# Kernel tuning notes

Measured on AMD Instinct MI355X. Metric: run time of the kernel, lower is better.

Reference implementation:

```python
"""One inference step of a 2-layer hybrid streaming encoder trunk, run for two request groups that share one set of weights.

Layer pattern: even layers = forgetting attention (FoX, 8 heads) || multi-scale causal pooling mixer (4 channel groups) as parallel head groups behind one combined input projection and one output projection; odd layers = stick-breaking attention (16 heads). Every layer is followed by a squared-ReLU MLP. Each sub-layer: RMSNorm -> adaLN shift/scale from c -> sub-layer -> gated residual add. One final RMSNorm.

Inputs:
  x_prompt (BATCH, SEQ, D_MODEL)          first SEQ frames of BATCH new streams (positions 0..SEQ-1)
  x_sample (DEC_BATCH, DEC_SEQ, D_MODEL)  next frames of DEC_BATCH running streams (positions PAST_LEN..)
  c_prompt (BATCH, D_MODEL), c_sample (DEC_BATCH, D_MODEL)  per-sequence conditioning vectors
  cache_fox_k, cache_fox_v (N_AB, DEC_BATCH, PAST_LEN, H_A, DH)   FoX K/V rows
  cache_fox_logf (N_AB, DEC_BATCH, PAST_LEN, H_A)                 FoX per-row log forget values
  state_pool (N_AB, DEC_BATCH, POOL_HIST, B_WIDTH)                last 15 pooling-input rows
  cache_sb_k, cache_sb_v (N_C, DEC_BATCH, PAST_LEN, H_C, DH)      stick-breaking K/V rows
  followed by the weights.
Returns the tuple
  (y_prompt (BATCH, SEQ, D_MODEL), y_sample (DEC_BATCH, DEC_SEQ, D_MODEL),
   fox_k_p, fox_v_p (N_AB, BATCH, SEQ, H_A, DH), fox_logf_p (N_AB, BATCH, SEQ, H_A),
   pool_p (N_AB, BATCH, POOL_HIST, B_WIDTH), sb_k_p, sb_v_p (N_C, BATCH, SEQ, H_C, DH),
   fox_k_s, fox_v_s (N_AB, DEC_BATCH, DEC_SEQ, H_A, DH), fox_logf_s (N_AB, DEC_BATCH, DEC_SEQ, H_A),
   pool_s (N_AB, DEC_BATCH, POOL_HIST, B_WIDTH), sb_k_s, sb_v_s (N_C, DEC_BATCH, DEC_SEQ, H_C, DH)).
"""
import jax, jax.numpy as jnp
from jax import lax

D_MODEL = 1024
BATCH = 2
SEQ = 8192
DEPTH = 2
DEC_BATCH = 16
DEC_SEQ = 16
PAST_LEN = 4096

Q_BLOCK = 128
DH = 64
H_A = 8
A_WIDTH = H_A * DH
B_WIDTH = D_MODEL - A_WIDTH
POOL_WINDOWS = (2, 4, 8, 16)
N_POOL_GROUPS = len(POOL_WINDOWS)
POOL_GC = B_WIDTH // N_POOL_GROUPS
POOL_HIST = max(POOL_WINDOWS) - 1
H_C = D_MODEL // DH
D_FF = 4 * D_MODEL
N_AB = (DEPTH + 1) // 2
N_C = DEPTH // 2
AB_IN = 3 * A_WIDTH + H_A + B_WIDTH
EPS = 1e-6


def _rmsnorm(x, g):
    xf = x.astype(jnp.float32)
    y = xf * lax.rsqrt(jnp.mean(xf * xf, axis=-1, keepdims=True) + EPS)
    return (y * g.astype(jnp.float32)).astype(x.dtype)


def _sq_relu_mlp(h, w_up, w_down):
    return jnp.square(jax.nn.relu(h @ w_up)) @ w_down


def _fox_attend(q, fq, q_pos, k, v, fk, k_pos):
    s = jnp.einsum("bqhd,bkhd->bhqk", q, k).astype(jnp.float32) * (DH ** -0.5)
    s = s + jnp.swapaxes(fq, 1, 2)[..., :, None] - jnp.swapaxes(fk, 1, 2)[..., None, :]
    mask = k_pos[None, :] <= q_pos[:, None]
    p = jax.nn.softmax(jnp.where(mask, s, -jnp.inf), axis=-1)
    return jnp.einsum("bhqk,bkhd->bqhd", p.astype(v.dtype), v)


def _sb_attend(q, q_pos, k, v, k_pos):
    z = jnp.einsum("bqhd,bkhd->bhqk", q, k).astype(jnp.float32) * (DH ** -0.5)
    valid = k_pos[None, :] < q_pos[:, None]
    log1m = jnp.where(valid, jax.nn.log_sigmoid(-z), 0.0)
    later = lax.cumsum(log1m, axis=3, reverse=True) - log1m
    a = jnp.where(valid, jnp.exp(jax.nn.log_sigmoid(z) + later), 0.0)
    return jnp.einsum("bhqk,bkhd->bqhd", a.astype(v.dtype), v)


def _query_blocks(attend, q_side, q_pos, kv_side):
    b, l = q_side[0].shape[:2]
    nb = l // Q_BLOCK
    qs = tuple(jnp.moveaxis(a.reshape((b, nb, Q_BLOCK) + a.shape[2:]), 1, 0) for a in q_side)
    ps = q_pos.reshape(nb, Q_BLOCK)
    out = lax.map(lambda blk: attend(*blk[0], blk[1], *kv_side), (qs, ps))
    return jnp.moveaxis(out, 0, 1).reshape((b, l) + out.shape[3:])


def _multiscale_pool(u, u_hist, p0):
    b, l, _ = u.shape
    u_ext = jnp.concatenate([u_hist.astype(u.dtype), u], axis=1)
    csum = jnp.cumsum(u_ext.astype(jnp.float32), axis=1)
    csum = jnp.concatenate([jnp.zeros((b, 1, B_WIDTH), jnp.float32), csum], axis=1)
    end = csum[:, POOL_HIST + 1:POOL_HIST + 1 + l]
    pos = p0 + jnp.arange(l)
    means = []
    for g, w in enumerate(POOL_WINDOWS):
        sl = slice(g * POOL_GC, (g + 1) * POOL_GC)
        start = csum[:, POOL_HIST + 1 - w:POOL_HIST + 1 - w + l, sl]
        cnt = jnp.minimum(pos + 1, w).astype(jnp.float32)[None, :, None]
        means.append((end[..., sl] - start) / cnt)
    pooled = jnp.concatenate(means, axis=-1) - u.astype(jnp.float32)
    return pooled.astype(u.dtype), u_ext[:, -POOL_HIST:]


def _ab_mixer(h, w_in, b_f, w_pool, pool_scale, w_out, past):
    b, l, _ = h.shape
    proj = h @ w_in
    q, k, v, f_logit, u = jnp.split(proj, [A_WIDTH, 2 * A_WIDTH, 3 * A_WIDTH, 3 * A_WIDTH + H_A], axis=-1)
    q = q.reshape(b, l, H_A, DH)
    k = k.reshape(b, l, H_A, DH)
    v = v.reshape(b, l, H_A, DH)
    logf = jax.nn.log_sigmoid((f_logit + b_f).astype(jnp.float32))
    if past is None:
        p0 = 0
        fcum = jnp.cumsum(logf, axis=1)
        pos = jnp.arange(l)
        a_out = _query_blocks(_fox_attend, (q, fcum), pos, (k, v, fcum, pos))
        u_hist = jnp.zeros((b, POOL_HIST, B_WIDTH), u.dtype)
    else:
        pk, pv, plogf, u_hist = past
        p0 = pk.shape[1]
        k_all = jnp.concatenate([pk.astype(k.dtype), k], axis=1)
        v_all = jnp.concatenate([pv.astype(v.dtype), v], axis=1)
        fcum = jnp.cumsum(jnp.concatenate([plogf.astype(jnp.float32), logf], axis=1), axis=1)
        k_pos = jnp.arange(p0 + l)
        q_pos = p0 + jnp.arange(l)
        a_out = _fox_attend(q, fcum[:, p0:], q_pos, k_all, v_all, fcum, k_pos)
    pooled, new_rows = _multiscale_pool(u, u_hist, p0)
    pooled = jnp.einsum("blgc,gce->blge", pooled.reshape(b, l, N_POOL_GROUPS, POOL_GC), w_pool)
    pooled = pooled.reshape(b, l, B_WIDTH) * pool_scale
    y = jnp.concatenate([a_out.reshape(b, l, A_WIDTH), pooled], axis=-1) @ w_out
    return y, (k, v, logf, new_rows)


def _sb_mixer(h, w_in, w_out, past):
    b, l, _ = h.shape
    q, k, v = jnp.split(h @ w_in, 3, axis=-1)
    q = q.reshape(b, l, H_C, DH)
    k = k.reshape(b, l, H_C, DH)
    v = v.reshape(b, l, H_C, DH)
    if past is None:
        pos = jnp.arange(l)
        out = _query_blocks(_sb_attend, (q,), pos, (k, v, pos))
    else:
        pk, pv = past
        p0 = pk.shape[1]
        k_all = jnp.concatenate([pk.astype(k.dtype), k], axis=1)
        v_all = jnp.concatenate([pv.astype(v.dtype), v], axis=1)
        out = _sb_attend(q, p0 + jnp.arange(l), k_all, v_all, jnp.arange(p0 + l))
    return out.reshape(b, l, D_MODEL) @ w_out, (k, v)


def _trunk(x, c, past, w_ada, b_ada, norm_g, w_in_ab, b_forget, w_pool, pool_scale,
           w_out_ab, w_in_sb, w_out_sb, w_up, w_down, final_g):
    fk_l, fv_l, fl_l, pool_l, sk_l, sv_l = [], [], [], [], [], []
    cond = jax.nn.silu(c)
    for i in range(DEPTH):
        j = i // 2
        mod = cond @ w_ada[i] + b_ada[i]
        sh1, sc1, g1, sh2, sc2, g2 = (m[:, None, :] for m in jnp.split(mod, 6, axis=-1))
        h = _rmsnorm(x, norm_g[i, 0]) * (1 + sc1) + sh1
        if i % 2 == 0:
            lp = None if past is None else (past[0][j], past[1][j], past[2][j], past[3][j])
            y, (k, v, lf, rows) = _ab_mixer(h, w_in_ab[j], b_forget[j], w_pool[j], pool_scale[j], w_out_ab[j], lp)
            fk_l.append(k)
            fv_l.append(v)
            fl_l.append(lf)
            pool_l.append(rows)
        else:
            lp = None if past is None else (past[4][j], past[5][j])
            y, (k, v) = _sb_mixer(h, w_in_sb[j], w_out_sb[j], lp)
            sk_l.append(k)
            sv_l.append(v)
        x = x + g1 * y
        h = _rmsnorm(x, norm_g[i, 1]) * (1 + sc2) + sh2
        x = x + g2 * _sq_relu_mlp(h, w_up[i], w_down[i])
    states = (jnp.stack(fk_l), jnp.stack(fv_l), jnp.stack(fl_l), jnp.stack(pool_l), jnp.stack(sk_l), jnp.stack(sv_l))
    return _rmsnorm(x, final_g), states


def setup_inputs(seed: int = 0) -> dict:
    key = jax.random.key(seed)
    ks = jax.random.split(key, 24)

    def nrm(k, shape, scale):
        return jax.random.normal(k, shape, jnp.float32) * scale

    return {
        "x_prompt": nrm(ks[0], (BATCH, SEQ, D_MODEL), 1.0),
        "x_sample": nrm(ks[1], (DEC_BATCH, DEC_SEQ, D_MODEL), 1.0),
        "c_prompt": nrm(ks[2], (BATCH, D_MODEL), 1.0),
        "c_sample": nrm(ks[3], (DEC_BATCH, D_MODEL), 1.0),
        "cache_fox_k": nrm(ks[4], (N_AB, DEC_BATCH, PAST_LEN, H_A, DH), 1.0),
        "cache_fox_v": nrm(ks[5], (N_AB, DEC_BATCH, PAST_LEN, H_A, DH), 1.0),
        "cache_fox_logf": jax.nn.log_sigmoid(2.0 + nrm(ks[6], (N_AB, DEC_BATCH, PAST_LEN, H_A), 1.0)),
        "state_pool": nrm(ks[7], (N_AB, DEC_BATCH, POOL_HIST, B_WIDTH), 1.0),
        "cache_sb_k": nrm(ks[8], (N_C, DEC_BATCH, PAST_LEN, H_C, DH), 1.0),
        "cache_sb_v": nrm(ks[9], (N_C, DEC_BATCH, PAST_LEN, H_C, DH), 1.0),
        "w_ada": nrm(ks[10], (DEPTH, D_MODEL, 6 * D_MODEL), 0.5 * D_MODEL ** -0.5),
        "b_ada": nrm(ks[11], (DEPTH, 6 * D_MODEL), 0.02),
        "norm_g": 1.0 + nrm(ks[12], (DEPTH, 2, D_MODEL), 0.1),
        "w_in_ab": nrm(ks[13], (N_AB, D_MODEL, AB_IN), D_MODEL ** -0.5),
        "b_forget": 2.0 + nrm(ks[14], (N_AB, H_A), 0.5),
        "w_pool": nrm(ks[15], (N_AB, N_POOL_GROUPS, POOL_GC, POOL_GC), POOL_GC ** -0.5),
        "pool_scale": 1.0 + nrm(ks[16], (N_AB, B_WIDTH), 0.1),
        "w_out_ab": nrm(ks[17], (N_AB, D_MODEL, D_MODEL), D_MODEL ** -0.5),
        "w_in_sb": nrm(ks[18], (N_C, D_MODEL, 3 * D_MODEL), D_MODEL ** -0.5),
        "w_out_sb": nrm(ks[19], (N_C, D_MODEL, D_MODEL), D_MODEL ** -0.5),
        "w_up": nrm(ks[20], (DEPTH, D_MODEL, D_FF), D_MODEL ** -0.5),
        "w_down": nrm(ks[21], (DEPTH, D_FF, D_MODEL), D_FF ** -0.5),
        "final_g": 1.0 + nrm(ks[22], (D_MODEL,), 0.1),
    }


def reference(x_prompt, x_sample, c_prompt, c_sample, cache_fox_k, cache_fox_v, cache_fox_logf,
              state_pool, cache_sb_k, cache_sb_v, w_ada, b_ada, norm_g, w_in_ab, b_forget, w_pool,
              pool_scale, w_out_ab, w_in_sb, w_out_sb, w_up, w_down, final_g):
    y_prompt, (fk_p, fv_p, fl_p, pool_p, sk_p, sv_p) = _trunk(
        x_prompt, c_prompt, None, w_ada, b_ada, norm_g, w_in_ab, b_forget, w_pool, pool_scale,
        w_out_ab, w_in_sb, w_out_sb, w_up, w_down, final_g)
    past = (cache_fox_k, cache_fox_v, cache_fox_logf, state_pool, cache_sb_k, cache_sb_v)
    y_sample, (fk_s, fv_s, fl_s, pool_s, sk_s, sv_s) = _trunk(
        x_sample, c_sample, past, w_ada, b_ada, norm_g, w_in_ab, b_forget, w_pool, pool_scale,
        w_out_ab, w_in_sb, w_out_sb, w_up, w_down, final_g)
    return (y_prompt, y_sample, fk_p, fv_p, fl_p, pool_p, sk_p, sv_p, fk_s, fv_s, fl_s, pool_s, sk_s, sv_s)
```

## Files before the change

kernel.hip:

```cpp
#include <hip/hip_runtime.h>
#include <hip/hip_cooperative_groups.h>
#include <cstdio>
#include <cstdint>
namespace cg = cooperative_groups;
__device__ __forceinline__ int tid_l() { int t = threadIdx.x; asm volatile("" : "+v"(t)); return t; }
namespace pg8 {
#define PG8_LAS __attribute__((address_space(3)))
typedef unsigned short bf16_t;
typedef short bf16x8 __attribute__((ext_vector_type(8)));
typedef float f32x4 __attribute__((ext_vector_type(4)));
typedef unsigned u32x4 __attribute__((ext_vector_type(4)));
constexpr int BM = 256, BK = 64, HALF = 128, HTB = HALF * BK * 2  , STAGE_BYTES = 8 * HTB, NXCD = 8, WGM = 8;

__host__ __device__ __forceinline__ int lds_byte(int r, int c) { const int st = (r >> 4) * 2 + (c >> 5), rr = r & 15, cc = c & 31, ob = rr * 64 + cc * 2; return st * 1024 + (ob ^ (((ob >> 9) & 1) << 5)); }
__host__ __device__ __forceinline__ void stage_rc(int b, int& R, int& C) { const int st = b / 1024, sb = b % 1024, swz = sb ^ (((sb >> 9) & 1) << 5); R = (st >> 1) * 16 + swz / 64; C = (st & 1) * 32 + (swz % 64) / 2; }
__host__ __device__ __forceinline__ int perm32(int rho) { const int n = rho >> 4, i = rho & 15; return 8 * (i >> 2) + 4 * n + (i & 3); }

struct Unit { int pm, pn; };
struct Gemm { const bf16_t* A; const bf16_t* Bt; int M, N, K; };

struct StaticOrder {
    int nM, nN, nwg, G, c;
    __host__ __device__ void init(int M, int N, int G_, int c_) { nM = M / BM; nN = N / BM; nwg = nM * nN; G = G_; c = c_; }
    __host__ __device__ bool next(int i, Unit& u) const {
// ... 283 lines not shown
                        if (t < TP) p.fl_p[(size_t)t * 8 + lane] = lf; else p.fl_s[(size_t)(t - TP) * 8 + lane] = lf; }
                }
            }
        }
    }
}
DI void final_norm_phase(const Params& p) {
    const int tid = tid_l(), lane = tid & 63, wave = tid >> 6;
    const int gw = blockIdx.x * NWV + wave, NGW = gridDim.x * NWV;
    for (int t0 = gw; t0 < TT; t0 += 4 * NGW) {
        f32x4 v[4][4];
#pragma unroll
        for (int r = 0; r < 4; ++r) { const int t = t0 + r * NGW; const int tc = t < TT ? t : t0; const float* xr = p.X + (size_t)tc * 1024;
#pragma unroll
            for (int j = 0; j < 4; ++j) v[r][j] = *(const f32x4*)(xr + 4 * lane + 256 * j); }
#pragma unroll
        for (int r = 0; r < 4; ++r) { const int t = t0 + r * NGW;
            if (t < TT) {
                float* yr = t < TP ? p.y_p + (size_t)t * 1024 : p.y_s + (size_t)(t - TP) * 1024;
                float ss = 0.f;
#pragma unroll
                for (int j = 0; j < 4; ++j) ss += (v[r][j][0] * v[r][j][0] + v[r][j][1] * v[r][j][1]) + (v[r][j][2] * v[r][j][2] + v[r][j][3] * v[r][j][3]);
                const float rstd = 1.0f / sqrtf(wave_sum(ss) * (1.0f / 1024.0f) + 1e-6f);
#pragma unroll
                for (int j = 0; j < 4; ++j) { const int col = 4 * lane + 256 * j; const f32x4 g = *(const f32x4*)(p.final_g + col); f32x4 y;
#pragma unroll
                    for (int e = 0; e < 4; ++e) y[e] = v[r][j][e] * rstd * g[e];
                    *(f32x4*)(yr + col) = y; }
            }
        }
    }
}

struct EmitQkvAB { bf16_t *Q, *Kp, *Vp; float *U, *fk_p, *fv_p, *fk_s, *fv_s;
    DI void emit(int t, int c, f32x4 v) const {
        if (c < 512) { st_bf4(Q + (size_t)t * 512 + c, v * (0.125f * LOG2E)); }
        else if (c < 1024) { const int cc = c - 512; if (t < TP) { st_bf4(Kp + (size_t)t * 512 + cc, v); *(f32x4*)(fk_p + (size_t)t * 512 + cc) = v; } else *(f32x4*)(fk_s + (size_t)(t - TP) * 512 + cc) = v; }
        else if (c < 1536) { const int cc = c - 1024; if (t < TP) { st_bf4(Vp + (size_t)t * 512 + cc, v); *(f32x4*)(fv_p + (size_t)t * 512 + cc) = v; } else *(f32x4*)(fv_s + (size_t)(t - TP) * 512 + cc) = v; }
        else { *(f32x4*)(U + (size_t)t * 512 + (c - 1536)) = v; }
    } };
struct EmitQkvSB { bf16_t *Q, *Kp, *Vp; float *sk_p, *sv_p, *sk_s, *sv_s;
    DI void emit(int t, int c, f32x4 v) const {
        if (c < 1024) { st_bf4(Q + (size_t)t * 1024 + c, v * (0.125f * LOG2E)); }
        else if (c < 2048) { const int cc = c - 1024; if (t < TP) { st_bf4(Kp + (size_t)t * 1024 + cc, v); *(f32x4*)(sk_p + (size_t)t * 1024 + cc) = v; } else *(f32x4*)(sk_s + (size_t)(t - TP) * 1024 + cc) = v; }
        else { const int cc = c - 2048; if (t < TP) { st_bf4(Vp + (size_t)t * 1024 + cc, v); *(f32x4*)(sv_p + (size_t)t * 1024 + cc) = v; } else *(f32x4*)(sv_s + (size_t)(t - TP) * 1024 + cc) = v; }
    } };
struct EmitRes { const float* xin_p; const float* xin_s; const float* modg; float* X;
    DI void emit(int t, int c, f32x4 v) const {
        const float* xr = t < TP ? xin_p + (size_t)t * 1024 : xin_s + (size_t)(t - TP) * 1024;
        const f32x4 x = *(const f32x4*)(xr + c), g = *(const f32x4*)(modg + (size_t)seq_of(t) * 6144 + c);
        *(f32x4*)(X + (size_t)t * 1024 + c) = x + g * v;
    } };
struct EmitUp { bf16_t* H;
    DI void emit(int t, int c, f32x4 v) const { f32x4 r;
#pragma unroll
        for (int e = 0; e < 4; ++e) { const float a = fmaxf(v[e], 0.f); r[e] = a * a; }
        st_bf4(H + (size_t)t * 4096 + c, r); } };

template <class F> struct EpiEmit {
    static constexpr bool PERM = false, AFTER_DRAIN = false;
    F f;
    DI void operator()(const pg8::f32x4 (&acc)[2][2][4][2], const pg8::Unit& u, int wr, int wc, int fr, int fq) const {
        const int row0 = u.pm * 256 + wr * 64 + fr, col0 = u.pn * 256 + wc * 32 + 4 * fq;
#pragma unroll
        for (int ai = 0; ai < 2; ++ai)
#pragma unroll
            for (int m = 0; m < 4; ++m)
#pragma unroll
                for (int bj = 0; bj < 2; ++bj)
#pragma unroll
                    for (int n = 0; n < 2; ++n) f.emit(row0 + ai * 128 + m * 16, col0 + bj * 128 + n * 16, acc[ai][bj][m][n]);
    }
};

template <class F, int KS>
DI void skinny_gemm(LAS unsigned char* lds, const bf16_t* A, const bf16_t* Bt, int N, int K, const F& f) {
    const int tid = tid_l(), lane = tid & 63, wave = tid >> 6, fr = lane & 15, fq = lane >> 4;
    constexpr int WPB = 8 / KS;
    const int wsub = wave % WPB, kh = wave / WPB, Kh = K / KS;
    LAS f32x4* red = (LAS f32x4*)lds;
    for (int item0 = blockIdx.x * WPB; item0 < N; item0 += gridDim.x * WPB) {
        const int item = item0 + wsub, rb = item & 15, cb = item >> 4;
        const bf16_t* ap = A + (size_t)(rb * 16 + fr) * K + kh * Kh + 8 * fq;
        const bf16_t* bp = Bt + (size_t)(cb * 16 + fr) * K + kh * Kh + 8 * fq;
        f32x4 acc = {0.f, 0.f, 0.f, 0.f};
        for (int ks = 0; ks < Kh; ks += 512) {
            bf16x8 a[16], b[16];
#pragma unroll
            for (int i = 0; i < 16; ++i) { a[i] = *(const bf16x8*)(ap + ks + 32 * i); b[i] = *(const bf16x8*)(bp + ks + 32 * i); }
#pragma unroll
            for (int i = 0; i < 16; ++i) acc = __builtin_amdgcn_mfma_f32_16x16x32_bf16(b[i], a[i], acc, 0, 0, 0);
        }
        if (KS == 2) { if (kh == 1) red[wsub * 64 + lane] = acc; __syncthreads(); if (kh == 0) acc = acc + red[wsub * 64 + lane]; }
        if (kh == 0) f.emit(TP + rb * 16 + fr, cb * 16 + 4 * fq, acc);
        if (KS == 2) __syncthreads();
    }
}

struct EpiUpPerm {
    static constexpr bool PERM = true, AFTER_DRAIN = false;
    bf16_t* H;
    DI void operator()(const pg8::f32x4 (&acc)[2][2][4][2], const pg8::Unit& u, int wr, int wc, int fr, int fq) const {
        const int row0 = u.pm * 256 + wr * 64 + fr, col0 = u.pn * 256 + wc * 32 + 8 * fq;
#pragma unroll
        for (int ai = 0; ai < 2; ++ai)
#pragma unroll
            for (int m = 0; m < 4; ++m) { bf16_t* rp = H + (size_t)(row0 + ai * 128 + m * 16) * 4096 + col0;
#pragma unroll
                for (int bj = 0; bj < 2; ++bj) { f32x4 a = acc[ai][bj][m][0], b = acc[ai][bj][m][1];
#pragma unroll
                    for (int e = 0; e < 4; ++e) { const float x = fmaxf(a[e], 0.f), y = fmaxf(b[e], 0.f); a[e] = x * x; b[e] = y * y; }
                    u32x4 w; w.x = cvtpk(a[0], a[1]); w.y = cvtpk(a[2], a[3]); w.z = cvtpk(b[0], b[1]); w.w = cvtpk(b[2], b[3]);
                    *(u32x4*)(rp + bj * 128) = w; } }
    }
};
DI void gemm_up(LAS unsigned char* lds, const bf16_t* A, const bf16_t* Bt, bf16_t* H) {
    { pg8::Gemm g{A, Bt, TP, 4096, 1024}; pg8::StaticOrder S; S.init(TP, 4096, (int)gridDim.x, (int)blockIdx.x);
      EpiUpPerm E{H};
      pg8::gemm_phase<EpiUpPerm, pg8::StaticOrder, true, true>(lds, g, S, E); }
    __syncthreads();
    EmitUp f{H};
    skinny_gemm<EmitUp, 1>(lds, A + (size_t)TP * 1024, Bt, 4096, 1024, f);
}

template <class F>
DI void gemm_all(LAS unsigned char* lds, const bf16_t* A, const bf16_t* Bt, int N, int K, const F& f) {
    { pg8::Gemm g{A, Bt, TP, N, K}; pg8::StaticOrder S; S.init(TP, N, (int)gridDim.x, (int)blockIdx.x);
      EpiEmit<F> E{f};
      pg8::gemm_phase<EpiEmit<F>, pg8::StaticOrder, true, true>(lds, g, S, E); }
    __syncthreads();
    if (K > 1024) skinny_gemm<F, 2>(lds, A + (size_t)TP * K, Bt, N, K, f); else skinny_gemm<F, 1>(lds, A + (size_t)TP * K, Bt, N, K, f);
}

template <int PER>
DI void scan_item(LAS unsigned char* lds, const float* src_a, int na, const float* src_b, int ntot, int stride, float* dst, int ndst) {
    const int tid = tid_l(), lane = tid & 63, wave = tid >> 6;
    LAS float* wt = (LAS float*)lds;
    float v[PER]; float tot = 0.f;
#pragma unroll
    for (int i = 0; i < PER; ++i) { const int pos = tid * PER + i; float x = 0.f; if (pos < na) x = src_a[(size_t)pos * stride]; else if (pos < ntot) x = src_b[(size_t)(pos - na) * stride]; tot += x; v[i] = tot; }
    float inc = tot;
#pragma unroll
    for (int o = 1; o < 64; o <<= 1) { const float t = __shfl_up(inc, o); if (lane >= o) inc += t; }
    __syncthreads();
    if (lane == 63) wt[wave] = inc;
    __syncthreads();
    float base = 0.f, total = 0.f;
#pragma unroll
    for (int w = 0; w < 8; ++w) { if (w < wave) base += wt[w]; total += wt[w]; }
    const float ex = base + inc - tot;
#pragma unroll
    for (int i = 0; i < PER; ++i) { const int pos = tid * PER + i; if (pos < ntot) dst[pos] = ex + v[i]; else if (pos < ndst) dst[pos] = total; }
}
DI float wave_max(float v) {
#pragma unroll
    for (int o = 1; o < 64; o <<= 1) v = fmaxf(v, __shfl_xor(v, o));
    return v;
}
template <bool SAMPLE>
DI void kn_item(const Params& p, LAS unsigned char* lds, int b, int h) {
    const int tid = tid_l(), lane = tid & 63, wave = tid >> 6;
    LAS float* knl = (LAS float*)(lds + 1024);
    constexpr int NT = SAMPLE ? 65 : 128;
    for (int tile = wave; tile < NT; tile += 8) {
        float ss = 0.f;
        if (!SAMPLE) { const u32x4* kp = (const u32x4*)(p.Kp + (size_t)(b * SEQ + 64 * tile + lane) * 512 + h * 64);
#pragma unroll
            for (int i = 0; i < 8; ++i) { const u32x4 w = kp[i];
#pragma unroll
                for (int e = 0; e < 4; ++e) { const float lo = __uint_as_float(w[e] << 16), hi = __uint_as_float(w[e] & 0xffff0000u); ss += lo * lo + hi * hi; } }
        } else { const float* kp = nullptr;
            if (tile < 64) kp = p.cfk + ((size_t)(b * PAST + 64 * tile + lane) * 8 + h) * 64; else if (lane < 16) kp = p.fk_s + ((size_t)(b * 16 + lane) * 8 + h) * 64;
            if (kp) {
#pragma unroll
                for (int i = 0; i < 16; ++i) { const f32x4 w = *(const f32x4*)(kp + 4 * i); ss += (w[0] * w[0] + w[1] * w[1]) + (w[2] * w[2] + w[3] * w[3]); } }
        }
        const float n = wave_max(sqrtf(ss));
        if (lane == 0) knl[tile] = n;
    }
    __syncthreads();
    if (tid < NT) { float m = 0.f; for (int i = 0; i <= tid; ++i) m = fmaxf(m, knl[i]); (SAMPLE ? p.KNs + (b * 8 + h) * 80 : p.KNp + (b * 8 + h) * 128)[tid] = m; }
    __syncthreads();
}
DI void phase3(const Params& p, LAS unsigned char* lds) {
    const int tid = tid_l();
    for (int it = blockIdx.x; it < 144; it += gridDim.x) {
        if (it < 16) { scan_item<16>(lds, p.fl_p + (size_t)(it >> 3) * SEQ * 8 + (it & 7), SEQ, nullptr, SEQ, 8, p.Fp + (size_t)it * SEQ, SEQ); kn_item<false>(p, lds, it >> 3, it & 7); }
        else { const int bh = it - 16, b = bh >> 3, h = bh & 7;
            scan_item<9>(lds, p.cfl + (size_t)b * PAST * 8 + h, PAST, p.fl_s + (size_t)b * 16 * 8 + h, PAST + 16, 8, p.Fs + (size_t)bh * LPAD, LPAD); kn_item<true>(p, lds, b, h); }
    }
    for (int i = blockIdx.x * NTHR + tid; i < TT * 128; i += gridDim.x * NTHR) {
        const int t = i >> 7, c = (i & 127) * 4, g = c >> 7, w = 2 << g;
        const f32x4 u = *(const f32x4*)(p.U + (size_t)t * 512 + c);
        f32x4 sum = u; float cnt;
        if (t < TP) { const int pos = t & (SEQ - 1); const int nw = pos + 1 < w ? pos + 1 : w; cnt = (float)nw;
            for (int k = 1; k < nw; ++k) sum += *(const f32x4*)(p.U + (size_t)(t - k) * 512 + c);
            if (pos >= SEQ - 15) *(f32x4*)(p.pool_p + ((size_t)(t >> 13) * 15 + (pos - (SEQ - 15))) * 512 + c) = u;
        } else { const int b = (t - TP) >> 4, loc = (t - TP) & 15; cnt = (float)w;
            for (int k = 1; k < w; ++k) { const int li = loc - k; sum += li >= 0 ? *(const f32x4*)(p.U + (size_t)(t - k) * 512 + c) : *(const f32x4*)(p.spool + ((size_t)b * 15 + 15 + li) * 512 + c); }
            if (loc >= 1) *(f32x4*)(p.pool_s + ((size_t)b * 15 + loc - 1) * 512 + c) = u;
        }
        f32x4 r;
#pragma unroll
        for (int e = 0; e < 4; ++e) r[e] = sum[e] / cnt - u[e];
        st_bf4(p.CAT + (size_t)t * 1024 + 512 + c, r);
    }
}

constexpr int AKS = 9216;
constexpr int ABUF = 2 * AKS + 272;
#define MFMA32(a, b, c) __builtin_amdgcn_mfma_f32_32x32x16_bf16((a), (b), (c), 0, 0, 0)
DI float max3f(float a, float b, float c) { float r; asm("v_max3_f32 %0, %1, %2, %3" : "=v"(r) : "v"(a), "v"(b), "v"(c)); return r; }
DI bf16x8 pack8(const f32x16& s, int base) { u32x4 w; w.x = cvtpk(s[base], s[base + 1]); w.y = cvtpk(s[base + 2], s[base + 3]); w.z = cvtpk(s[base + 4], s[base + 5]); w.w = cvtpk(s[base + 6], s[base + 7]); return __builtin_bit_cast(bf16x8, w); }
#define TR4(O) "ds_read_b64_tr_b16 %" #O ", %16 offset:"
#define TR16(v, addr) asm volatile( \
    "ds_read_b64_tr_b16 %0, %16\n\tds_read_b64_tr_b16 %1, %16 offset:64\n\tds_read_b64_tr_b16 %2, %16 offset:576\n\tds_read_b64_tr_b16 %3, %16 offset:640\n\t" \
    "ds_read_b64_tr_b16 %4, %16 offset:1152\n\tds_read_b64_tr_b16 %5, %16 offset:1216\n\tds_read_b64_tr_b16 %6, %16 offset:1728\n\tds_read_b64_tr_b16 %7, %16 offset:1792\n\t" \
    "ds_read_b64_tr_b16 %8, %16 offset:2304\n\tds_read_b64_tr_b16 %9, %16 offset:2368\n\tds_read_b64_tr_b16 %10, %16 offset:2880\n\tds_read_b64_tr_b16 %11, %16 offset:2944\n\t" \
    "ds_read_b64_tr_b16 %12, %16 offset:3456\n\tds_read_b64_tr_b16 %13, %16 offset:3520\n\tds_read_b64_tr_b16 %14, %16 offset:4032\n\tds_read_b64_tr_b16 %15, %16 offset:4096" \
    : "=&v"(v[0]), "=&v"(v[1]), "=&v"(v[2]), "=&v"(v[3]), "=&v"(v[4]), "=&v"(v[5]), "=&v"(v[6]), "=&v"(v[7]), "=&v"(v[8]), "=&v"(v[9]), "=&v"(v[10]), "=&v"(v[11]), "=&v"(v[12]), "=&v"(v[13]), "=&v"(v[14]), "=&v"(v[15]) \
    : "v"(addr) : "memory")
#define TRWAIT(v) asm volatile("s_waitcnt lgkmcnt(0)" : "+v"(v[0]), "+v"(v[1]), "+v"(v[2]), "+v"(v[3]), "+v"(v[4]), "+v"(v[5]), "+v"(v[6]), "+v"(v[7]), "+v"(v[8]), "+v"(v[9]), "+v"(v[10]), "+v"(v[11]), "+v"(v[12]), "+v"(v[13]), "+v"(v[14]), "+v"(v[15]) :: "memory")

template <int MODE>
DI void s_tile(LAS unsigned char* lds, unsigned kaddr, unsigned faddr, const bf16x8 (&qf)[4], f32x16& s0, f32x16& s1) {
    if (MODE == 0) {
#pragma unroll
        for (int g = 0; g < 4; ++g) { const f32x4 f0 = *(const LAS f32x4*)(lds + faddr + 16 * g), f1 = *(const LAS f32x4*)(lds + faddr + 64 + 16 * g);
#pragma unroll
            for (int r = 0; r < 4; ++r) { s0[4 * g + r] = f0[r]; s1[4 * g + r] = f1[r]; } }
    } else {
#pragma unroll
        for (int i = 0; i < 16; ++i) { s0[i] = 0.f; s1[i] = 0.f; }
    }
#pragma unroll
    for (int s = 0; s < 4; ++s) { const bf16x8 k0 = *(const LAS bf16x8*)(lds + kaddr + s * 32), k1 = *(const LAS bf16x8*)(lds + kaddr + 16 * 144 + s * 32);
        s0 = MFMA32(k0, qf[s], s0); s1 = MFMA32(k1, qf[s], s1); }
}
DI float fox_max(f32x16& s0, f32x16& s1, bool domask, int kpos0, int qpos) {
    if (domask) {
#pragma unroll
        for (int i = 0; i < 16; ++i) { if (kpos0 + i > qpos) s0[i] = -INFINITY; if (kpos0 + 16 + i > qpos) s1[i] = -INFINITY; }
    }
    float tmax = fmaxf(s0[0], s1[0]);
#pragma unroll
    for (int i = 1; i < 16; ++i) tmax = max3f(tmax, s0[i], s1[i]);
    return fmaxf(tmax, __shfl_xor(tmax, 32));
}
DI void fox_rest(f32x16& s0, f32x16& s1, f32x16& o0, f32x16& o1, float& m_run, float& l_run, float tmax) {
    const float m_new = fmaxf(m_run, tmax);
    if (__builtin_amdgcn_ballot_w64(m_new - m_run > 8.0f) != 0ull) {
        const float alpha = __builtin_amdgcn_exp2f(m_run - m_new);
        m_run = m_new; l_run *= alpha;
#pragma unroll
        for (int i = 0; i < 16; ++i) { o0[i] *= alpha; o1[i] *= alpha; }
    }
    float ls = 0.f;
#pragma unroll
    for (int i = 0; i < 16; ++i) { const float p0 = __builtin_amdgcn_exp2f(s0[i] - m_run), p1 = __builtin_amdgcn_exp2f(s1[i] - m_run); s0[i] = p0; s1[i] = p1; ls += p0 + p1; }
    l_run += ls;
}
DI void sb_weights(f32x16& s0, f32x16& s1, float& R, bool domask, int kpos0, int qpos, int hh) {
#pragma unroll
    for (int i = 0; i < 16; ++i) { s0[i] = __builtin_amdgcn_rcpf(1.0f + __builtin_amdgcn_exp2f(s0[i])); s1[i] = __builtin_amdgcn_rcpf(1.0f + __builtin_amdgcn_exp2f(s1[i])); }
    if (domask) {
#pragma unroll
        for (int i = 0; i < 16; ++i) { if (kpos0 + i >= qpos) s0[i] = 1.0f; if (kpos0 + 16 + i >= qpos) s1[i] = 1.0f; }
    }
    float c = 1.0f;
#pragma unroll
    for (int i = 15; i >= 0; --i) { const float cn = c * s1[i]; s1[i] = c - cn; c = cn; }
#pragma unroll
    for (int i = 15; i >= 0; --i) { const float cn = c * s0[i]; s0[i] = c - cn; c = cn; }
    const float cp = __shfl_xor(c, 32);
    const float scale = hh == 0 ? R * cp : R;
#pragma unroll
    for (int i = 0; i < 16; ++i) { s0[i] *= scale; s1[i] *= scale; }
    R = R * (c * cp);
}
DI void pv_tile(const s16x4 (&v)[16], const f32x16& s0, const f32x16& s1, f32x16& o0, f32x16& o1) {
    bf16x8 pf;
    pf = pack8(s0, 0); o0 = MFMA32(__builtin_shufflevector(v[0], v[2], 0, 1, 2, 3, 4, 5, 6, 7), pf, o0); o1 = MFMA32(__builtin_shufflevector(v[1], v[3], 0, 1, 2, 3, 4, 5, 6, 7), pf, o1);
    pf = pack8(s0, 8); o0 = MFMA32(__builtin_shufflevector(v[4], v[6], 0, 1, 2, 3, 4, 5, 6, 7), pf, o0); o1 = MFMA32(__builtin_shufflevector(v[5], v[7], 0, 1, 2, 3, 4, 5, 6, 7), pf, o1);
    pf = pack8(s1, 0); o0 = MFMA32(__builtin_shufflevector(v[8], v[10], 0, 1, 2, 3, 4, 5, 6, 7), pf, o0); o1 = MFMA32(__builtin_shufflevector(v[9], v[11], 0, 1, 2, 3, 4, 5, 6, 7), pf, o1);
    pf = pack8(s1, 8); o0 = MFMA32(__builtin_shufflevector(v[12], v[14], 0, 1, 2, 3, 4, 5, 6, 7), pf, o0); o1 = MFMA32(__builtin_shufflevector(v[13], v[15], 0, 1, 2, 3, 4, 5, 6, 7), pf, o1);
}
DI void attn_store(bf16_t* op, const f32x16& o0, const f32x16& o1) {
#pragma unroll
    for (int g = 0; g < 4; ++g) { u32x2 w0, w1; w0.x = cvtpk(o0[4 * g], o0[4 * g + 1]); w0.y = cvtpk(o0[4 * g + 2], o0[4 * g + 3]); w1.x = cvtpk(o1[4 * g], o1[4 * g + 1]); w1.y = cvtpk(o1[4 * g + 2], o1[4 * g + 3]);
        *(u32x2*)(op + 8 * g) = w0; *(u32x2*)(op + 32 + 8 * g) = w1; }
}

template <int MODE>
DI void tile_compute(unsigned va, f32x16& c0, f32x16& c1, f32x16& o0, f32x16& o1, float& m_run, float& l_run, float& R, bool domask, int kpos0, int qpos, int hh) {
    if (MODE == 0) {
        const float tmax = fox_max(c0, c1, domask, kpos0, qpos);
        if (__builtin_amdgcn_ballot_w64(tmax - m_run > -126.0f) == 0ull) return;
        s16x4 v[16];
        TR16(v, va);
        fox_rest(c0, c1, o0, o1, m_run, l_run, tmax);
        TRWAIT(v);
        pv_tile(v, c0, c1, o0, o1);
    } else {
        if (__builtin_amdgcn_ballot_w64(R != 0.f) == 0ull) return;
        s16x4 v[16];
        TR16(v, va);
        sb_weights(c0, c1, R, domask, kpos0, qpos, hh);
        TRWAIT(v);
        pv_tile(v, c0, c1, o0, o1);
    }
}
DI void sb_post(LAS unsigned char* lds, int t, int wave, int lane, bool notdone) { const bool any = __builtin_amdgcn_ballot_w64(notdone) != 0ull; if (lane == 0) *(LAS unsigned*)(lds + LDS_RING + 64 + (t & 1) * 32 + wave * 4) = any ? 1u : 0u; }
DI bool fox_notdone(float qn, float kn, float bmax, float m_run) { return qn * kn * 1.01f + bmax + 1.0f > m_run - 126.0f; }
DI bool sb_all_done(LAS unsigned char* lds, int t) { const LAS u32x4* fp = (const LAS u32x4*)(lds + LDS_RING + 64 + (t & 1) * 32); const u32x4 a = fp[0], b = fp[1];
    return __builtin_amdgcn_readfirstlane((a.x | a.y | a.z | a.w) | (b.x | b.y | b.z | b.w)) == 0u; }

template <int MODE, bool DIAG>
DI void prompt_iter(LAS unsigned char* lds, unsigned ldsb, int t, int jt_w, int qpos, int hh, const bf16x8 (&qf)[4], unsigned kofs, unsigned fofs, unsigned vofs,
                    f32x16& c0, f32x16& c1, f32x16& n0, f32x16& n1, f32x16& o0, f32x16& o1, float& m_run, float& l_run, float& R) {
    if (t >= 1 && (!DIAG || t - 1 <= jt_w)) { const unsigned bo = ((t - 1) % 3) * ABUF; s_tile<MODE>(lds, bo + kofs, bo + fofs, qf, n0, n1); }
    if (!DIAG || t <= jt_w) tile_compute<MODE>(ldsb + (t % 3) * ABUF + vofs, c0, c1, o0, o1, m_run, l_run, R, DIAG && (t == jt_w), 64 * t + 32 * hh, qpos, hh);
}
template <int MODE, int H>
DI void attn_prompt(const Params& p, LAS unsigned char* lds, int b, int head, int qb) {
    constexpr int PITCH = H * 64;
    const int tid = tid_l(), lane = tid & 63, wave = tid >> 6, l31 = lane & 31, hh = lane >> 5;
    const int row = tid >> 3, ch = tid & 7;
    const int top = 4 * qb + 3, jt_w = 4 * qb + (wave >> 1), qpos = 256 * qb + 32 * wave + l31, qrow = b * SEQ + qpos;
    bf16x8 qf[4];
    { const bf16_t* qp = p.Q + (size_t)qrow * PITCH + head * 64 + 8 * hh;
#pragma unroll
      for (int s = 0; s < 4; ++s) qf[s] = *(const bf16x8*)(qp + 16 * s); }
    const float* Fh = p.Fp + (size_t)(b * 8 + (MODE == 0 ? head : 0)) * SEQ;
    float fref = 0.f; if (MODE == 0) fref = Fh[256 * qb];
    const float* KNh = p.KNp + (b * 8 + (MODE == 0 ? head : 0)) * 128;
    float qn = 0.f;
    if (MODE == 0) {
#pragma unroll
        for (int s_ = 0; s_ < 4; ++s_)
#pragma unroll
            for (int j = 0; j < 8; ++j) { const float x = __uint_as_float(((unsigned)(unsigned short)qf[s_][j]) << 16); qn += x * x; }
        qn += __shfl_xor(qn, 32); qn = sqrtf(qn); }
    f32x16 o0, o1;
#pragma unroll
    for (int i = 0; i < 16; ++i) { o0[i] = 0.f; o1[i] = 0.f; }
    float m_run = -INFINITY, l_run = 0.f, R = 1.0f;
    u32x4 kA, vA, kB, vB; float fA = 0.f, fB = 0.f;
    const bf16_t* kg = p.Kp + (size_t)(b * SEQ + row) * PITCH + head * 64 + ch * 8;
    const bf16_t* vg = p.Vp + (size_t)(b * SEQ + row) * PITCH + head * 64 + ch * 8;
#define PL_LOAD(JT, KR, VR, FR) do { const int jt_ = (JT); KR = *(const u32x4*)(kg + (size_t)jt_ * 64 * PITCH); VR = *(const u32x4*)(vg + (size_t)jt_ * 64 * PITCH); \
        if (MODE == 0 && tid < 65) FR = tid < 64 ? (fref - Fh[64 * jt_ + tid]) * LOG2E : KNh[jt_]; } while (0)
#define PL_STORE(JT, KR, VR, FR) do { const unsigned bo_ = (unsigned)(((JT) % 3) * ABUF); *(LAS u32x4*)(lds + bo_ + row * 144 + ch * 16) = KR; *(LAS u32x4*)(lds + bo_ + AKS + row * 144 + ch * 16) = VR; \
        if (MODE == 0 && tid < 65) *(LAS float*)(lds + bo_ + 2 * AKS + tid * 4) = FR; } while (0)
#define PL_STAGE(T, KR, VR, FR) do { if ((T) >= 2) PL_STORE((T) - 2, KR, VR, FR); if ((T) >= 4) PL_LOAD((T) - 4, KR, VR, FR); } while (0)
    const unsigned ldsb = (unsigned)(uintptr_t)lds;
    const unsigned krow = 32 * ((l31 >> 2) & 1) + 4 * (l31 >> 3) + (l31 & 3);
    const unsigned kofs = krow * 144 + hh * 16, fofs = 2 * AKS + hh * 128;
    const unsigned vofs = AKS + (32 * hh + ((lane & 15) >> 2)) * 144 + 32 * ((lane >> 4) & 1) + 8 * (lane & 3);
// ... 255 lines not shown
```

Baseline: 1.594 ms.

## Coalesce key-norm reads and dynamically schedule templated pooling tasks

The key-norm pass now has groups of lanes cooperatively load one key row with vector loads and reduce it with shuffles. Previously each lane read a whole row on its own, which gave strided, uncoalesced access. The pooling loop is rewritten as templated per-window tasks with fully unrolled, batched loads, and the mapping groups threads so each wave handles one window size. Work is handed out in chunks through an atomic counter instead of a static grid stride. This adds an atomic and two barriers per chunk, and depends on a counter at ctl+320 being reset elsewhere.

New measurement: 1.494 ms. 1.07x faster.

```diff
diff --git a/kernel.hip b/kernel.hip
--- a/kernel.hip
+++ b/kernel.hip
@@ -459,35 +459,66 @@
 #pragma unroll
     for (int i = 0; i < PER; ++i) { const int pos = tid * PER + i; if (pos < ntot) dst[pos] = ex + v[i]; else if (pos < ndst) dst[pos] = total; }
 }
-DI float wave_max(float v) {
-#pragma unroll
-    for (int o = 1; o < 64; o <<= 1) v = fmaxf(v, __shfl_xor(v, o));
-    return v;
-}
 template <bool SAMPLE>
 DI void kn_item(const Params& p, LAS unsigned char* lds, int b, int h) {
     const int tid = tid_l(), lane = tid & 63, wave = tid >> 6;
     LAS float* knl = (LAS float*)(lds + 1024);
     constexpr int NT = SAMPLE ? 65 : 128;
     for (int tile = wave; tile < NT; tile += 8) {
-        float ss = 0.f;
-        if (!SAMPLE) { const u32x4* kp = (const u32x4*)(p.Kp + (size_t)(b * SEQ + 64 * tile + lane) * 512 + h * 64);
-#pragma unroll
-            for (int i = 0; i < 8; ++i) { const u32x4 w = kp[i];
-#pragma unroll
-                for (int e = 0; e < 4; ++e) { const float lo = __uint_as_float(w[e] << 16), hi = __uint_as_float(w[e] & 0xffff0000u); ss += lo * lo + hi * hi; } }
-        } else { const float* kp = nullptr;
-            if (tile < 64) kp = p.cfk + ((size_t)(b * PAST + 64 * tile + lane) * 8 + h) * 64; else if (lane < 16) kp = p.fk_s + ((size_t)(b * 16 + lane) * 8 + h) * 64;
-            if (kp) {
-#pragma unroll
-                for (int i = 0; i < 16; ++i) { const f32x4 w = *(const f32x4*)(kp + 4 * i); ss += (w[0] * w[0] + w[1] * w[1]) + (w[2] * w[2] + w[3] * w[3]); } }
+        float mx = 0.f;
+        if (!SAMPLE) { const int sub = lane & 7, r8 = lane >> 3;
+            const bf16_t* kp = p.Kp + (size_t)(b * SEQ + 64 * tile + r8) * 512 + h * 64 + 8 * sub;
+            u32x4 w[8];
+#pragma unroll
+            for (int i = 0; i < 8; ++i) w[i] = *(const u32x4*)(kp + (size_t)(8 * i) * 512);
+#pragma unroll
+            for (int i = 0; i < 8; ++i) { float ss = 0.f;
+#pragma unroll
+                for (int e = 0; e < 4; ++e) { const float lo = __uint_as_float(w[i][e] << 16), hi = __uint_as_float(w[i][e] & 0xffff0000u); ss += lo * lo + hi * hi; }
+                ss += __shfl_xor(ss, 1); ss += __shfl_xor(ss, 2); ss += __shfl_xor(ss, 4); mx = fmaxf(mx, ss); }
+            mx = fmaxf(mx, __shfl_xor(mx, 8)); mx = fmaxf(mx, __shfl_xor(mx, 16)); mx = fmaxf(mx, __shfl_xor(mx, 32));
+        } else { const int sub = lane & 15, r4 = lane >> 4;
+            f32x4 w[16];
+            if (tile < 64) { const float* kp = p.cfk + ((size_t)(b * PAST + 64 * tile + r4) * 8 + h) * 64 + 4 * sub;
+#pragma unroll
+                for (int i = 0; i < 16; ++i) w[i] = *(const f32x4*)(kp + (size_t)(4 * i) * 512);
+            } else { const float* kp = p.fk_s + ((size_t)(b * 16 + r4) * 8 + h) * 64 + 4 * sub;
+#pragma unroll
+                for (int i = 0; i < 16; ++i) w[i] = i < 4 ? *(const f32x4*)(kp + (size_t)(4 * i) * 512) : (f32x4){0.f, 0.f, 0.f, 0.f}; }
+#pragma unroll
+            for (int i = 0; i < 16; ++i) { float ss = (w[i][0] * w[i][0] + w[i][1] * w[i][1]) + (w[i][2] * w[i][2] + w[i][3] * w[i][3]);
+                ss += __shfl_xor(ss, 1); ss += __shfl_xor(ss, 2); ss += __shfl_xor(ss, 4); ss += __shfl_xor(ss, 8); mx = fmaxf(mx, ss); }
+            mx = fmaxf(mx, __shfl_xor(mx, 16)); mx = fmaxf(mx, __shfl_xor(mx, 32));
         }
-        const float n = wave_max(sqrtf(ss));
-        if (lane == 0) knl[tile] = n;
+        if (lane == 0) knl[tile] = sqrtf(mx);
     }
     __syncthreads();
     if (tid < NT) { float m = 0.f; for (int i = 0; i <= tid; ++i) m = fmaxf(m, knl[i]); (SAMPLE ? p.KNs + (b * 8 + h) * 80 : p.KNp + (b * 8 + h) * 128)[tid] = m; }
     __syncthreads();
+}
+template <int W>
+DI void pool_task(const Params& p, int t, int c) {
+    const f32x4 u = *(const f32x4*)(p.U + (size_t)t * 512 + c);
+    f32x4 r[W - 1]; f32x4 sum = u; float cnt;
+    if (t < TP) { const int pos = t & (SEQ - 1);
+#pragma unroll
+        for (int k = 1; k < W; ++k) r[k - 1] = *(const f32x4*)(p.U + (size_t)(pos >= k ? t - k : t) * 512 + c);
+#pragma unroll
+        for (int k = 1; k < W; ++k) if (pos >= k) sum += r[k - 1];
+        cnt = (float)(pos + 1 < W ? pos + 1 : W);
+        if (pos >= SEQ - 15) *(f32x4*)(p.pool_p + ((size_t)(t >> 13) * 15 + (pos - (SEQ - 15))) * 512 + c) = u;
+    } else { const int b = (t - TP) >> 4, loc = (t - TP) & 15;
+#pragma unroll
+        for (int k = 1; k < W; ++k) { const int li = loc - k; r[k - 1] = li >= 0 ? *(const f32x4*)(p.U + (size_t)(t - k) * 512 + c) : *(const f32x4*)(p.spool + ((size_t)b * 15 + 15 + li) * 512 + c); }
+#pragma unroll
+        for (int k = 1; k < W; ++k) sum += r[k - 1];
+        cnt = (float)W;
+        if (loc >= 1) *(f32x4*)(p.pool_s + ((size_t)b * 15 + loc - 1) * 512 + c) = u;
+    }
+    f32x4 o;
+#pragma unroll
+    for (int e = 0; e < 4; ++e) o[e] = sum[e] / cnt - u[e];
+    st_bf4(p.CAT + (size_t)t * 1024 + 512 + c, o);
 }
 DI void phase3(const Params& p, LAS unsigned char* lds) {
     const int tid = tid_l();
@@ -496,21 +527,17 @@
         else { const int bh = it - 16, b = bh >> 3, h = bh & 7;
             scan_item<9>(lds, p.cfl + (size_t)b * PAST * 8 + h, PAST, p.fl_s + (size_t)b * 16 * 8 + h, PAST + 16, 8, p.Fs + (size_t)bh * LPAD, LPAD); kn_item<true>(p, lds, b, h); }
     }
-    for (int i = blockIdx.x * NTHR + tid; i < TT * 128; i += gridDim.x * NTHR) {
-        const int t = i >> 7, c = (i & 127) * 4, g = c >> 7, w = 2 << g;
-        const f32x4 u = *(const f32x4*)(p.U + (size_t)t * 512 + c);
-        f32x4 sum = u; float cnt;
-        if (t < TP) { const int pos = t & (SEQ - 1); const int nw = pos + 1 < w ? pos + 1 : w; cnt = (float)nw;
-            for (int k = 1; k < nw; ++k) sum += *(const f32x4*)(p.U + (size_t)(t - k) * 512 + c);
-            if (pos >= SEQ - 15) *(f32x4*)(p.pool_p + ((size_t)(t >> 13) * 15 + (pos - (SEQ - 15))) * 512 + c) = u;
-        } else { const int b = (t - TP) >> 4, loc = (t - TP) & 15; cnt = (float)w;
-            for (int k = 1; k < w; ++k) { const int li = loc - k; sum += li >= 0 ? *(const f32x4*)(p.U + (size_t)(t - k) * 512 + c) : *(const f32x4*)(p.spool + ((size_t)b * 15 + 15 + li) * 512 + c); }
-            if (loc >= 1) *(f32x4*)(p.pool_s + ((size_t)b * 15 + loc - 1) * 512 + c) = u;
-        }
-        f32x4 r;
-#pragma unroll
-        for (int e = 0; e < 4; ++e) r[e] = sum[e] / cnt - u[e];
-        st_bf4(p.CAT + (size_t)t * 1024 + 512 + c, r);
+    volatile LAS int* slotw = (volatile LAS int*)(lds + LDS_RING);
+    for (;;) {
+        __syncthreads();
+        if (threadIdx.x == 0) *slotw = (int)atomicAdd(p.ctl + 320, 1u);
+        __syncthreads();
+        const int chunk = *slotw;
+        if (chunk >= (TT * 128) / 4096) break;
+#pragma unroll 1
+        for (int j = 0; j < 8; ++j) { const int i = chunk * 4096 + j * NTHR + tid;
+            const int g = (i >> 6) & 3, t = 2 * (i >> 8) + ((i >> 5) & 1), c = (g * 32 + (i & 31)) * 4;
+            if (g == 0) pool_task<2>(p, t, c); else if (g == 1) pool_task<4>(p, t, c); else if (g == 2) pool_task<8>(p, t, c); else pool_task<16>(p, t, c); }
     }
 }
 
```
